# Kernel optimization log

Hardware: AMD Instinct MI355X
Metric: run time of the kernel (lower is better)

The kernel has to match this reference:

```python
"""Hybrid diffusion / flow-matching backbone layer over latent tokens with a context prefix.

Each layer is a single pre-RMSNorm, adaLN-modulated mixer sub-layer. Two token mixers run in
parallel on the same modulated input: (A) multi-head latent attention (low-rank compressed
q and kv, decoupled shared rotary key using 2-D axial rotary positions) and (B) 2-D
neighbourhood attention over the latent grid with a learned per-head relative-position bias.
Both draw their inputs from ONE combined input projection; each branch has a Mamba-style
SiLU gate path, is projected to D_MODEL, and the branches are merged by per-channel sigmoid
gates followed by one output projection. Context tokens pass through the same weights
(modulated by c_ctx), read only context; latent queries attend to their latent keys plus all
context keys in one softmax.

Inputs: x (BATCH, SEQ, D_MODEL), c (BATCH, D_MODEL), ctx (BATCH, CTX_LEN, D_MODEL),
        c_ctx (D_MODEL,), plus per-layer weights with a leading DEPTH axis.
Output: (BATCH, SEQ, D_MODEL) latent stream after the final RMSNorm.
"""
import jax, jax.numpy as jnp
from jax import lax
import numpy as np

D_MODEL = 1024
BATCH = 4
SEQ = 4096
DEPTH = 1

GRID_W = 64
CTX_LEN = 256
MLA_HEADS = 8
MLA_NOPE = 64
MLA_ROPE = 32
MLA_V = 64
Q_LORA = 256
KV_LORA = 128
MLA_WIDTH = MLA_HEADS * MLA_V
NA_HEADS = 8
NA_DIM = 64
NA_KR = 8
NA_KC = 16
NA_WIDTH = NA_HEADS * NA_DIM

ROPE_THETA = 10000.0
Q_BLOCK = 128
EPS = 1e-6

KV_SPLITS = (KV_LORA, MLA_ROPE, NA_WIDTH, NA_WIDTH)
Q_SPLITS = (Q_LORA, MLA_WIDTH, NA_WIDTH, NA_WIDTH, D_MODEL, D_MODEL)
KV_COLS = KV_LORA + MLA_ROPE + 2 * NA_WIDTH
IN_WIDTH = KV_COLS + Q_LORA + MLA_WIDTH + 2 * NA_WIDTH + 2 * D_MODEL


def rmsnorm(x, g):
    xf = x.astype(jnp.float32)
    y = xf * lax.rsqrt(jnp.mean(xf * xf, axis=-1, keepdims=True) + EPS)
    return (y * g.astype(jnp.float32)).astype(x.dtype)


def split_cols(p, sizes):
    idx = np.cumsum(np.array(sizes))[:-1].tolist()
    return jnp.split(p, idx, axis=-1)


def heads(t, n):
    b, s, _ = t.shape
    return t.reshape(b, s, n, -1)


def rope_1d(x, pos):
    half = x.shape[-1] // 2
    freqs = ROPE_THETA ** (-jnp.arange(half, dtype=jnp.float32) / half)
    ang = pos.astype(jnp.float32)[:, None] * freqs[None, :]
    cos = jnp.cos(ang)[None, :, None, :]
    sin = jnp.sin(ang)[None, :, None, :]
    x1 = x[..., :half].astype(jnp.float32)
    x2 = x[..., half:].astype(jnp.float32)
    out = jnp.concatenate([x1 * cos - x2 * sin, x2 * cos + x1 * sin], axis=-1)
    return out.astype(x.dtype)


def rope_2d(x, rows, cols):
    d = x.shape[-1] // 2
    return jnp.concatenate([rope_1d(x[..., :d], rows), rope_1d(x[..., d:], cols)], axis=-1)


def mla_q(cq, g_cq, w_uq):
    b, s, _ = cq.shape
    q = (rmsnorm(cq, g_cq) @ w_uq).reshape(b, s, MLA_HEADS, MLA_NOPE + MLA_ROPE)
    return q[..., :MLA_NOPE], q[..., MLA_NOPE:]


def mla_kv(ckv, g_ckv, w_ukv):
    b, s, _ = ckv.shape
    kv = (rmsnorm(ckv, g_ckv) @ w_ukv).reshape(b, s, MLA_HEADS, MLA_NOPE + MLA_V)
    return kv[..., :MLA_NOPE], kv[..., MLA_NOPE:]


def block_attention(q, k, v, scale):
    b, s, h, dk = q.shape
    dv = v.shape[-1]
    nb = s // Q_BLOCK
    qb = q.reshape(b, nb, Q_BLOCK, h, dk).transpose(1, 0, 2, 3, 4)

    def one(qblk):
        sc = jnp.einsum('bqhd,bkhd->bhqk', qblk, k, preferred_element_type=jnp.float32) * scale
        p = jax.nn.softmax(sc, axis=-1).astype(v.dtype)
        return jnp.einsum('bhqk,bkhd->bqhd', p, v)

    o = lax.map(one, qb)
    return o.transpose(1, 0, 2, 3, 4).reshape(b, s, h * dv)


def neighborhood_attention(q, k, v, kc, vc, rpb):
    b, s, h, d = q.shape
    rows = s // GRID_W
    kr = min(NA_KR, rows)
    qg = q.reshape(b, rows, GRID_W, h, d)
    kg = k.reshape(b, rows, GRID_W, h, d)
    vg = v.reshape(b, rows, GRID_W, h, d)
    col = jnp.arange(GRID_W)
    c_start = jnp.clip(col - NA_KC // 2, 0, GRID_W - NA_KC)
    c_idx = c_start[:, None] + jnp.arange(NA_KC)[None, :]
    c_off = c_idx - col[:, None] + (NA_KC - 1)
    scale = d ** -0.5

    def one_row(r):
        r_start = jnp.clip(r - kr // 2, 0, rows - kr)
        k_slab = lax.dynamic_slice_in_dim(kg, r_start, kr, axis=1)
        v_slab = lax.dynamic_slice_in_dim(vg, r_start, kr, axis=1)
        k_win = k_slab[:, :, c_idx]
        v_win = v_slab[:, :, c_idx]
        qr = lax.dynamic_index_in_dim(qg, r, axis=1, keepdims=False)
        r_off = r_start + jnp.arange(kr) - r + (NA_KR - 1)
        bias = rpb[:, r_off[:, None, None], c_off[None, :, :]]
        bias = bias.transpose(0, 2, 1, 3).reshape(h, GRID_W, kr * NA_KC).astype(jnp.float32)
        s_win = jnp.einsum('bwhd,brwchd->bhwrc', qr, k_win, preferred_element_type=jnp.float32)
        s_win = s_win.reshape(b, h, GRID_W, kr * NA_KC) * scale + bias[None]
        s_ctx = jnp.einsum('bwhd,blhd->bhwl', qr, kc, preferred_element_type=jnp.float32) * scale
        p = jax.nn.softmax(jnp.concatenate([s_win, s_ctx], axis=-1), axis=-1).astype(v.dtype)
        p_win = p[..., :kr * NA_KC].reshape(b, h, GRID_W, kr, NA_KC)
        p_ctx = p[..., kr * NA_KC:]
        return (jnp.einsum('bhwrc,brwchd->bwhd', p_win, v_win)
                + jnp.einsum('bhwl,blhd->bwhd', p_ctx, vc))

    o = lax.map(one_row, jnp.arange(rows))
    return o.transpose(1, 0, 2, 3, 4).reshape(b, s, h * d)


def setup_inputs(seed: int = 0) -> dict:
    key = jax.random.key(seed)
    ks = jax.random.split(key, 20)
    n = jax.random.normal
    D = D_MODEL
    return {
        "x": n(ks[0], (BATCH, SEQ, D), jnp.float32),
        "c": n(ks[1], (BATCH, D), jnp.float32),
        "ctx": n(ks[2], (BATCH, CTX_LEN, D), jnp.float32),
        "c_ctx": n(ks[3], (D,), jnp.float32),
        "w_mod": n(ks[4], (DEPTH, D, 3 * D), jnp.float32) * (0.5 * D ** -0.5),
        "b_mod": n(ks[5], (DEPTH, 3 * D), jnp.float32) * 0.01,
        "norm_g": 1.0 + 0.05 * n(ks[6], (DEPTH, D), jnp.float32),
        "w_in": n(ks[7], (DEPTH, D, IN_WIDTH), jnp.float32) * D ** -0.5,
        "g_cq": 1.0 + 0.05 * n(ks[8], (DEPTH, Q_LORA), jnp.float32),
        "w_uq": n(ks[9], (DEPTH, Q_LORA, MLA_HEADS * (MLA_NOPE + MLA_ROPE)), jnp.float32) * Q_LORA ** -0.5,
        "g_ckv": 1.0 + 0.05 * n(ks[10], (DEPTH, KV_LORA), jnp.float32),
        "w_ukv": n(ks[11], (DEPTH, KV_LORA, MLA_HEADS * (MLA_NOPE + MLA_V)), jnp.float32) * KV_LORA ** -0.5,
        "rpb": 0.02 * n(ks[12], (DEPTH, NA_HEADS, 2 * NA_KR - 1, 2 * NA_KC - 1), jnp.float32),
        "w_oa": n(ks[13], (DEPTH, MLA_WIDTH, D), jnp.float32) * MLA_WIDTH ** -0.5,
        "w_ob": n(ks[14], (DEPTH, NA_WIDTH, D), jnp.float32) * NA_WIDTH ** -0.5,
        "w_out": n(ks[15], (DEPTH, D, D), jnp.float32) * D ** -0.5,
        "final_g": 1.0 + 0.05 * n(ks[16], (D,), jnp.float32),
    }


def reference(x, c, ctx, c_ctx, w_mod, b_mod, norm_g, w_in, g_cq, w_uq, g_ckv, w_ukv,
              rpb, w_oa, w_ob, w_out, final_g):
    b, s, _ = x.shape
    t = jnp.arange(s)
    row_pos = t // GRID_W
    col_pos = t % GRID_W
    mla_scale = (MLA_NOPE + MLA_ROPE) ** -0.5
    na_scale = NA_DIM ** -0.5
    sc = jax.nn.silu(c)
    scc = jax.nn.silu(c_ctx)
    for i in range(DEPTH):
        last = i == DEPTH - 1
        shift, scale, gate = jnp.split((sc @ w_mod[i] + b_mod[i])[:, None, :], 3, axis=-1)
        shift_c, scale_c, gate_c = jnp.split(scc @ w_mod[i] + b_mod[i], 3, axis=-1)
        h = rmsnorm(x, norm_g[i]) * (1 + scale) + shift
        hc = rmsnorm(ctx, norm_g[i]) * (1 + scale_c) + shift_c

        ckv, kr, kb, vb, cq, za, qb, zb, ga, gb = split_cols(h @ w_in[i], KV_SPLITS + Q_SPLITS)
        if last:
            c_ckv, c_kr, c_kb, c_vb = split_cols(hc @ w_in[i][:, :KV_COLS], KV_SPLITS)
        else:
            (c_ckv, c_kr, c_kb, c_vb, c_cq, c_za, c_qb, c_zb, c_ga, c_gb) = split_cols(
                hc @ w_in[i], KV_SPLITS + Q_SPLITS)

        qa_n, qa_r = mla_q(cq, g_cq[i], w_uq[i])
        qa = jnp.concatenate([qa_n, rope_2d(qa_r, row_pos, col_pos)], axis=-1)
        ka_n, va = mla_kv(ckv, g_ckv[i], w_ukv[i])
        ka_r = rope_2d(kr[:, :, None, :], row_pos, col_pos)
        ka = jnp.concatenate([ka_n, jnp.broadcast_to(ka_r, ka_n.shape[:-1] + (MLA_ROPE,))], axis=-1)
        kca_n, vca = mla_kv(c_ckv, g_ckv[i], w_ukv[i])
        kca = jnp.concatenate(
            [kca_n, jnp.broadcast_to(c_kr[:, :, None, :], kca_n.shape[:-1] + (MLA_ROPE,))], axis=-1)
        oa = block_attention(qa, jnp.concatenate([ka, kca], axis=1),
                             jnp.concatenate([va, vca], axis=1), mla_scale)

        ob = neighborhood_attention(heads(qb, NA_HEADS), heads(kb, NA_HEADS), heads(vb, NA_HEADS),
                                    heads(c_kb, NA_HEADS), heads(c_vb, NA_HEADS), rpb[i])

        ya = (oa * jax.nn.silu(za)) @ w_oa[i]
        yb = (ob * jax.nn.silu(zb)) @ w_ob[i]
        y = (jax.nn.sigmoid(ga) * ya + jax.nn.sigmoid(gb) * yb) @ w_out[i]

        if not last:
            qca_n, qca_r = mla_q(c_cq, g_cq[i], w_uq[i])
            oca = block_attention(jnp.concatenate([qca_n, qca_r], axis=-1), kca, vca, mla_scale)
            ocb = block_attention(heads(c_qb, NA_HEADS), heads(c_kb, NA_HEADS),
                                  heads(c_vb, NA_HEADS), na_scale)
            yca = (oca * jax.nn.silu(c_za)) @ w_oa[i]
            ycb = (ocb * jax.nn.silu(c_zb)) @ w_ob[i]
            yc = (jax.nn.sigmoid(c_ga) * yca + jax.nn.sigmoid(c_gb) * ycb) @ w_out[i]
            ctx = ctx + gate_c * yc

        x = x + gate * y
    return rmsnorm(x, final_g)
```

## Files before the change

kernel.hip:

```cpp
#include <hip/hip_runtime.h>
#include <hip/hip_bf16.h>
#include <cstdio>
#include <cstdint>
#include <cmath>

#ifndef MK_N_LAUNCHES
#define MK_N_LAUNCHES 1
#endif

namespace pg8 {
#define PG8_LAS __attribute__((address_space(3)))
typedef unsigned short bf16_t;
typedef short bf16x8 __attribute__((ext_vector_type(8)));
typedef float f32x4 __attribute__((ext_vector_type(4)));
typedef unsigned u32x4 __attribute__((ext_vector_type(4)));
typedef unsigned u32x2 __attribute__((ext_vector_type(2)));
constexpr int BM = 256, BK = 64, HALF = 128, HTB = HALF * BK * 2  , STAGE_BYTES = 8 * HTB, NXCD = 8, WGM = 8;

__host__ __device__ __forceinline__ int lds_byte(int r, int c) { const int st = (r >> 4) * 2 + (c >> 5), rr = r & 15, cc = c & 31, ob = rr * 64 + cc * 2; return st * 1024 + (ob ^ (((ob >> 9) & 1) << 5)); }
__host__ __device__ __forceinline__ void stage_rc(int b, int& R, int& C) { const int st = b / 1024, sb = b % 1024, swz = sb ^ (((sb >> 9) & 1) << 5); R = (st >> 1) * 16 + swz / 64; C = (st & 1) * 32 + (swz % 64) / 2; }
__host__ __device__ __forceinline__ int perm32(int rho) { const int n = rho >> 4, i = rho & 15; return 8 * (i >> 2) + 4 * n + (i & 3); }

struct Unit { int ta, tb, kind; };
typedef float f32x2_cv __attribute__((ext_vector_type(2))); typedef __bf16 bf16x2_cv __attribute__((ext_vector_type(2)));
// ... 9 lines not shown
    for (int i = 0; i < 2; ++i) { int R, C; stage_rc(tid * 16 + i * 8192, R, C); const int Rb = Epi::PERM ? ((R & ~31) + perm32(R & 31)) : R;
        voffA[i] = (unsigned)(R * K + C) * 2u; voffB[i] = (unsigned)(Rb * K + C) * 2u; }
    const size_t kstep = (size_t)(BK * 2);
    const size_t hstep = (size_t)HALF * K * 2;
    const unsigned ldsw = (unsigned)wid * 1024u;
    const int aoff = lds_byte(wr * 64 + fr, fq * 8), boff = lds_byte(wc * 32 + fr, fq * 8);
#define PG8_SA(b, h) (((b) * 2 + (h)) * HTB)
#define PG8_SB(b, h) ((4 + (b) * 2 + (h)) * HTB)
#define PG8_STAGE(bufoff, gbase, voff) do { _Pragma("unroll") for (int _i = 0; _i < 2; ++_i) \
        __builtin_amdgcn_global_load_lds((const unsigned*)((const char*)(gbase) + (voff)[_i]), (PG8_LAS unsigned*)(lds + (bufoff) + ldsw + _i * 8192), 16, 0, 0); } while (0)
#define PG8_LDA(dst, b, h) do { _Pragma("unroll") for (int m = 0; m < 4; ++m) _Pragma("unroll") for (int k = 0; k < 2; ++k) dst[m][k] = *(const PG8_LAS bf16x8*)(lds + PG8_SA(b, h) + aoff + m * 2048 + k * 1024); } while (0)
#define PG8_LDB(dst, b, h) do { _Pragma("unroll") for (int n = 0; n < 2; ++n) _Pragma("unroll") for (int k = 0; k < 2; ++k) dst[n][k] = *(const PG8_LAS bf16x8*)(lds + PG8_SB(b, h) + boff + n * 2048 + k * 1024); } while (0)
#define PG8_MMA(ai, bj, At, Bt) do { __builtin_amdgcn_s_setprio(1); _Pragma("unroll") for (int m = 0; m < 4; ++m) _Pragma("unroll") for (int n = 0; n < 2; ++n) _Pragma("unroll") for (int k = 0; k < 2; ++k) \
        acc[ai][bj][m][n] = __builtin_amdgcn_mfma_f32_16x16x32_bf16(Bt[n][k], At[m][k], acc[ai][bj][m][n], 0, 0, 0); __builtin_amdgcn_s_setprio(0); } while (0)
#define PG8_WAIT_V(n) asm volatile("s_waitcnt vmcnt(" #n ")" ::: "memory")
#define PG8_WAIT_L(n) asm volatile("s_waitcnt lgkmcnt(" #n ")" ::: "memory")
#define PG8_BAR __builtin_amdgcn_s_barrier()
#define PG8_SCHED __builtin_amdgcn_sched_barrier(0)
    Unit cur, nxt; int ui = 0;
    if (!S.next(0, cur)) return;
    f32x4 acc[2][2][4][2];
#pragma unroll
    for (int a = 0; a < 2; ++a)
#pragma unroll
        for (int b = 0; b < 2; ++b)
#pragma unroll
            for (int m = 0; m < 4; ++m)
#pragma unroll
                for (int n = 0; n < 2; ++n) acc[a][b][m][n] = (f32x4){0.f, 0.f, 0.f, 0.f};
    bf16x8 At[4][2], B0[2][2], B1[2][2];
    const char* cA = S.aptr(cur); const char* cB = S.bptr(cur);
    if constexpr (SP2) {
        PG8_STAGE(PG8_SB(0, 0), cB, voffB); PG8_STAGE(PG8_SB(0, 1), cB + hstep, voffB); PG8_STAGE(PG8_SA(0, 0), cA, voffA); PG8_STAGE(PG8_SA(0, 1), cA + hstep, voffA);
        if (wr == 1) PG8_BAR;
        PG8_WAIT_V(2); PG8_BAR;
        PG8_STAGE(PG8_SB(1, 0), cB + kstep, voffB); PG8_STAGE(PG8_SA(1, 0), cA + kstep, voffA); PG8_STAGE(PG8_SB(1, 1), cB + hstep + kstep, voffB);
        PG8_WAIT_V(6); PG8_BAR;
    } else {
        PG8_STAGE(PG8_SB(0, 0), cB, voffB); PG8_STAGE(PG8_SA(0, 0), cA, voffA); PG8_STAGE(PG8_SB(0, 1), cB + hstep, voffB); PG8_STAGE(PG8_SA(0, 1), cA + hstep, voffA);
        if (wr == 1) PG8_BAR;
        PG8_WAIT_V(4); PG8_BAR;
        PG8_STAGE(PG8_SB(1, 0), cB + kstep, voffB); PG8_STAGE(PG8_SA(1, 0), cA + kstep, voffA); PG8_STAGE(PG8_SB(1, 1), cB + hstep + kstep, voffB);
        PG8_WAIT_V(6); PG8_BAR;
    }
    for (;;) {
        const bool has_next = S.next(ui + 1, nxt);
        const char* nA = has_next ? S.aptr(nxt) : cA; const char* nB = has_next ? S.bptr(nxt) : cB;
        for (int t = 0; t < nt; t += 2) {
            const bool last = (t == nt - 2);
            const char* a1 = cA + (size_t)(t + 1) * kstep;
            const char* a2 = last ? nA : cA + (size_t)(t + 2) * kstep; const char* b2 = last ? nB : cB + (size_t)(t + 2) * kstep;
            const char* a3 = a2 + kstep; const char* b3 = b2 + kstep;
            if constexpr (SP2) {
            PG8_LDB(B0, 0, 0); PG8_LDB(B1, 0, 1); PG8_SCHED; PG8_LDA(At, 0, 0); PG8_STAGE(PG8_SA(1, 1), a1 + hstep, voffA);
            PG8_WAIT_V(8); PG8_WAIT_L(0); PG8_BAR; PG8_MMA(0, 0, At, B0); PG8_MMA(0, 1, At, B1); PG8_BAR; PG8_SCHED;
            PG8_LDA(At, 0, 1); PG8_STAGE(PG8_SB(0, 0), b2, voffB); PG8_STAGE(PG8_SB(0, 1), b2 + hstep, voffB); PG8_STAGE(PG8_SA(0, 0), a2, voffA);
            PG8_WAIT_V(8); PG8_WAIT_L(0); PG8_BAR; PG8_MMA(1, 0, At, B0); PG8_MMA(1, 1, At, B1); PG8_BAR; PG8_SCHED;
            PG8_LDB(B0, 1, 0); PG8_LDB(B1, 1, 1); PG8_SCHED; PG8_LDA(At, 1, 0); PG8_STAGE(PG8_SA(0, 1), a2 + hstep, voffA);
            PG8_WAIT_V(8); PG8_WAIT_L(0); PG8_BAR; PG8_MMA(0, 0, At, B0); PG8_MMA(0, 1, At, B1); PG8_BAR; PG8_SCHED;
            PG8_LDA(At, 1, 1); PG8_STAGE(PG8_SB(1, 0), b3, voffB); PG8_STAGE(PG8_SB(1, 1), b3 + hstep, voffB); PG8_STAGE(PG8_SA(1, 0), a3, voffA);
            PG8_WAIT_V(8); PG8_WAIT_L(0); PG8_BAR; PG8_MMA(1, 0, At, B0); PG8_MMA(1, 1, At, B1); PG8_BAR; PG8_SCHED;
            } else {
            PG8_LDB(B0, 0, 0); PG8_SCHED; PG8_LDA(At, 0, 0); PG8_STAGE(PG8_SA(1, 1), a1 + hstep, voffA);
            PG8_WAIT_L(8); PG8_BAR; PG8_WAIT_L(0); PG8_MMA(0, 0, At, B0); PG8_BAR; PG8_SCHED;
            PG8_LDB(B1, 0, 1); PG8_STAGE(PG8_SB(0, 0), b2, voffB);
            PG8_BAR; PG8_WAIT_L(0); PG8_MMA(0, 1, At, B1); PG8_BAR;
            PG8_LDA(At, 0, 1); PG8_STAGE(PG8_SA(0, 0), a2, voffA);
            PG8_BAR; PG8_WAIT_L(0); PG8_MMA(1, 0, At, B0); PG8_BAR; PG8_SCHED;
            PG8_STAGE(PG8_SB(0, 1), b2 + hstep, voffB);
            PG8_WAIT_V(6); PG8_BAR; PG8_MMA(1, 1, At, B1); PG8_BAR;
            PG8_LDB(B0, 1, 0); PG8_SCHED; PG8_LDA(At, 1, 0); PG8_STAGE(PG8_SA(0, 1), a2 + hstep, voffA);
            PG8_WAIT_L(8); PG8_BAR; PG8_WAIT_L(0); PG8_MMA(0, 0, At, B0); PG8_BAR; PG8_SCHED;
            PG8_LDB(B1, 1, 1); PG8_STAGE(PG8_SB(1, 0), b3, voffB);
            PG8_BAR; PG8_WAIT_L(0); PG8_MMA(0, 1, At, B1); PG8_BAR;
            PG8_LDA(At, 1, 1); PG8_STAGE(PG8_SA(1, 0), a3, voffA);
            PG8_BAR; PG8_WAIT_L(0); PG8_MMA(1, 0, At, B0); PG8_BAR; PG8_SCHED;
            PG8_STAGE(PG8_SB(1, 1), b3 + hstep, voffB);
            PG8_WAIT_V(6); PG8_BAR; PG8_MMA(1, 1, At, B1); PG8_BAR;
            }
        }
        if constexpr (ALIGN_EPI) { if (wr == 0) PG8_BAR; }
        if constexpr (!Epi::AFTER_DRAIN) { E(acc, cur, wr, wc, fr, fq); }
        if (!has_next) break;
#pragma unroll
        for (int a = 0; a < 2; ++a)
#pragma unroll
            for (int b = 0; b < 2; ++b)
#pragma unroll
                for (int m = 0; m < 4; ++m)
#pragma unroll
                    for (int n = 0; n < 2; ++n) acc[a][b][m][n] = (f32x4){0.f, 0.f, 0.f, 0.f};
        cur = nxt; cA = nA; cB = nB; ++ui;
        if constexpr (ALIGN_EPI) { if (wr == 1) PG8_BAR; }
    }
    PG8_WAIT_V(0);
    if constexpr (!ALIGN_EPI) { if (wr == 0) PG8_BAR; }
    PG8_BAR;
    if constexpr (Epi::AFTER_DRAIN) { E.fused(acc, cur, wr, wc, fr, fq, lds, wid, lane); }
#undef PG8_SA
#undef PG8_SB
#undef PG8_STAGE
#undef PG8_LDA
#undef PG8_LDB
#undef PG8_MMA
#undef PG8_WAIT_V
#undef PG8_WAIT_L
#undef PG8_BAR
#undef PG8_SCHED
}
}


constexpr int NWAVES = 8;
constexpr int DM = 1024, NB = 4, SEQ = 4096, CTXL = 256, TK = SEQ + CTXL;
constexpr int MLAT = NB * SEQ, MCTX = NB * CTXL, MALL = MLAT + MCTX;
constexpr int INW = 5024, NIN = 5120;
constexpr int NH = 8;
constexpr float EPS = 1e-6f;
constexpr float LOG2E = 1.4426950408889634f;
constexpr float MLA_C2 = 0.10206207261596577f * LOG2E;
constexpr float NA_C2 = 0.125f * LOG2E;

constexpr size_t MiB = 1u << 20;
constexpr size_t WS_CTL = 0, CTL_ZERO_BYTES = 64 * 1024;
constexpr size_t WS_WIN = 2 * MiB;
constexpr size_t WS_WUQ = 12 * MiB;
constexpr size_t WS_WUKV = 12 * MiB + 512 * 1024;
constexpr size_t WS_WOA = 13 * MiB, WS_WOB = 14 * MiB, WS_WOUT = 15 * MiB;
constexpr size_t WS_MOD = 17 * MiB;
constexpr size_t WS_ROPE = 17 * MiB + 256 * 1024;
constexpr size_t WS_SSQQ = 17 * MiB + 512 * 1024;
constexpr size_t WS_SSQKV = 18 * MiB;
constexpr size_t WS_SSQO = 18 * MiB + 512 * 1024;
constexpr size_t WS_H = 20 * MiB;
constexpr size_t WS_QA = 20 * MiB;
constexpr size_t WS_T0 = 54 * MiB;
constexpr size_t WS_CQ = 63 * MiB;
constexpr size_t WS_KB = 71 * MiB;
constexpr size_t WS_VBT = 88 * MiB;
constexpr size_t WS_M = 71 * MiB;
constexpr size_t WS_QB = 105 * MiB;
constexpr size_t WS_SZA = 121 * MiB;
constexpr size_t WS_SZB = 137 * MiB;
constexpr size_t WS_SGA = 153 * MiB;
constexpr size_t WS_SGB = 185 * MiB;
constexpr size_t WS_END = 217 * MiB;
constexpr size_t DO_KA = 0, DO_VAT = 26 * MiB;
constexpr int CW_BAR = 1024;

constexpr int RING_BYTES = 131072, MISC_OFF = RING_BYTES + 320, LDS_BYTES = 147456;

#define GAS __attribute__((address_space(1)))
#define LAS __attribute__((address_space(3)))
typedef unsigned short bf16;
typedef unsigned v4u __attribute__((ext_vector_type(4)));
typedef unsigned v2u __attribute__((ext_vector_type(2)));
typedef float f32x4 __attribute__((ext_vector_type(4)));
typedef float f32x16 __attribute__((ext_vector_type(16)));
typedef short bf16x8 __attribute__((ext_vector_type(8)));
typedef short s16x4 __attribute__((ext_vector_type(4)));
__device__ __forceinline__ unsigned f2bf(float f) { unsigned u = __builtin_bit_cast(unsigned, f); return (u + 0x7fffu + ((u >> 16) & 1u)) >> 16; }
__device__ __forceinline__ unsigned pk2(float lo, float hi) { return f2bf(lo) | (f2bf(hi) << 16); }
__device__ __forceinline__ float bf_lo(unsigned w) { return __builtin_bit_cast(float, w << 16); }
__device__ __forceinline__ float bf_hi(unsigned w) { return __builtin_bit_cast(float, w & 0xffff0000u); }
__device__ __forceinline__ float fast_rcp(float x) { return __builtin_amdgcn_rcpf(x); }
__device__ __forceinline__ float sigmoidf_(float x) { return fast_rcp(1.f + __builtin_amdgcn_exp2f(-x * LOG2E)); }
__device__ __forceinline__ float siluf_(float x) { return x * sigmoidf_(x); }
#define XB_TMO      128
#define XB_XCNT(j)  (256  + 64 * (j))
#define XB_XSUB(j)  (1280 + 64 * (j))
#define XB_XGEN(j)  (2304 + 64 * (j))
#define XB_TOP      3328
#define XB_TOPGEN   3392
#define XCD_BAR_WORDS 3456
// ... 148 lines not shown
#pragma unroll
                for (int j = 0; j < 12; ++j) acc[b][j] += s[b] * w[j];
        }
#pragma unroll
        for (int b = 0; b < 5; ++b)
#pragma unroll
            for (int j = 0; j < 12; ++j) { const float v = wave_sum(acc[b][j]); if (lane == 0) red[wave * 60 + b * 12 + j] = v; }
        __syncthreads();
        if (tid < 60) { float v = 0.f;
#pragma unroll
            for (int w8 = 0; w8 < 8; ++w8) v += red[w8 * 60 + tid];
            const int b = tid / 12, j = tid % 12;
            ((float*)(ws + WS_MOD))[b * 3072 + c0 + j] = v + P.b_mod[c0 + j]; }
        __syncthreads();
    }
}

__device__ __forceinline__ void p1_hconv(const Ptrs& P, int lane, int wave, int G) {
    const int gw = blockIdx.x * NWAVES + wave, NGW = G * NWAVES;
    const float* MOD = (const float*)(P.ws + WS_MOD);
    bf16* H = (bf16*)(P.ws + WS_H);
    for (int row = gw; row < MALL; row += NGW) {
        const float* xr = row < MLAT ? P.x + (size_t)row * DM : P.ctx + (size_t)(row - MLAT) * DM;
        const int mb = row < MLAT ? (row >> 12) : 4;
        const f32x4* x4 = (const f32x4*)xr + lane;
        f32x4 v[4]; float s = 0.f;
#pragma unroll
        for (int j = 0; j < 4; ++j) { v[j] = x4[64 * j]; s += (v[j][0] * v[j][0] + v[j][1] * v[j][1]) + (v[j][2] * v[j][2] + v[j][3] * v[j][3]); }
        const float rstd = 1.0f / sqrtf(wave_sum(s) * (1.f / DM) + EPS);
        const f32x4* g4 = (const f32x4*)P.norm_g + lane;
        const f32x4* sh4 = (const f32x4*)(MOD + mb * 3072) + lane;
        const f32x4* sc4 = (const f32x4*)(MOD + mb * 3072 + 1024) + lane;
        unsigned long long* o8 = (unsigned long long*)(H + (size_t)row * DM) + lane;
#pragma unroll
        for (int j = 0; j < 4; ++j) {
            const f32x4 g = g4[64 * j], sh = sh4[64 * j], sc = sc4[64 * j];
            f32x4 h;
#pragma unroll
            for (int e = 0; e < 4; ++e) h[e] = (v[j][e] * rstd * g[e]) * (1.f + sc[e]) + sh[e];
            o8[64 * j] = (unsigned long long)pk2(h[0], h[1]) | ((unsigned long long)pk2(h[2], h[3]) << 32);
        }
    }
}

using pg8::Unit;
using pg8::cvt_pk_bf16;
__device__ __forceinline__ v4u pack8(const f32x4& a, const f32x4& b) { v4u w; w.x = cvt_pk_bf16(a[0], a[1]); w.y = cvt_pk_bf16(a[2], a[3]); w.z = cvt_pk_bf16(b[0], b[1]); w.w = cvt_pk_bf16(b[2], b[3]); return w; }

__device__ __forceinline__ void rope8(float (&v)[8], int fq, int t, const float2* tab) {
    const int pos = (fq < 2) ? (t >> 6) : (t & 63);
    const float sgn = (fq & 1) ? 1.f : -1.f;
#pragma unroll
    for (int i = 0; i < 8; ++i) { const float pv = __shfl_xor(v[i], 16); const float2 cs = tab[pos * 8 + i]; v[i] = v[i] * cs.x + sgn * pv * cs.y; }
}

struct SchedG1 {
    int G, c; const char* H; const char* W;
    static constexpr size_t TS = (size_t)256 * 1024 * 2;
    __device__ __forceinline__ bool next(int i, Unit& u) const {
        const int L = i * G + c; if (L >= 1280) return false;
        int pm, pn;
        tile_remap(L, 64, 20, pm, pn);
        if (pn == 3 || pn == 4) { u.kind = 1; u.ta = pn; u.tb = pm; } else { u.kind = 0; u.ta = pm; u.tb = pn; }
        return true;
    }
    __device__ __forceinline__ const char* aptr(const Unit& u) const { return (u.kind == 1 ? W : H) + (size_t)u.ta * TS; }
    __device__ __forceinline__ const char* bptr(const Unit& u) const { return (u.kind == 1 ? H : W) + (size_t)u.tb * TS; }
};
struct SchedG1C {
    int nC, c; const char* H; const char* W;
    static constexpr size_t TS = (size_t)256 * 1024 * 2;
    __device__ __forceinline__ bool next(int i, Unit& u) const {
        if (c >= nC) return false;
        const int k = i * nC + c; if (k >= 20) return false;
        const int pm = 64 + k / 5, pn = k % 5;
        if (pn == 3 || pn == 4) { u.kind = 1; u.ta = pn; u.tb = pm; } else { u.kind = 0; u.ta = pm; u.tb = pn; }
        return true;
    }
    __device__ __forceinline__ const char* aptr(const Unit& u) const { return (u.kind == 1 ? W : H) + (size_t)u.ta * TS; }
    __device__ __forceinline__ const char* bptr(const Unit& u) const { return (u.kind == 1 ? H : W) + (size_t)u.tb * TS; }
};
struct EpiG1 {
    static constexpr bool PERM = true, AFTER_DRAIN = false;
    unsigned char* ws; unsigned char* dout;
    __device__ __forceinline__ void operator()(const f32x4 (&acc)[2][2][4][2], const Unit& u, int wr, int wc, int fr, int fq) const {
        using pg8::HALF;
        if (u.kind == 1) {
            bf16* VBT = (bf16*)(ws + WS_VBT);
#pragma unroll
            for (int bj = 0; bj < 2; ++bj) {
                int b, t; row_bt(256 * u.tb + HALF * bj + 32 * wc + 8 * fq, b, t);
#pragma unroll
                for (int ai = 0; ai < 2; ++ai)
#pragma unroll
                    for (int m = 0; m < 4; ++m) { const int vc = 256 * (u.ta - 3) + HALF * ai + 64 * wr + 16 * m + fr, h = vc >> 6, dv = vc & 63;
                        *(v4u*)(VBT + ((size_t)((b * NH + h) * 64 + dv)) * TK + t) = pack8(acc[ai][bj][m][0], acc[ai][bj][m][1]); }
            }
            return;
        }
        const int pn = u.tb;
        const float2* tab = (const float2*)(ws + WS_ROPE);
#pragma unroll
        for (int ai = 0; ai < 2; ++ai)
#pragma unroll
            for (int m = 0; m < 4; ++m) {
                const int row = 256 * u.ta + HALF * ai + 64 * wr + 16 * m + fr; int b, t; row_bt(row, b, t);
                float qq = 0.f;
#pragma unroll
                for (int bj = 0; bj < 2; ++bj) {
                    const int col = HALF * bj + 32 * wc + 8 * fq;
                    const f32x4 v0 = acc[ai][bj][m][0], v1 = acc[ai][bj][m][1];
                    if (pn == 0) {
                        *(v4u*)((bf16*)(ws + WS_T0) + (size_t)row * 256 + col) = pack8(v0, v1);
                        if (bj == 0) { float q = (v0[0] * v0[0] + v0[1] * v0[1]) + (v0[2] * v0[2] + v0[3] * v0[3]) + (v1[0] * v1[0] + v1[1] * v1[1]) + (v1[2] * v1[2] + v1[3] * v1[3]);
                            q += __shfl_xor(q, 16); q += __shfl_xor(q, 32); if (fq == 0) ((float*)(ws + WS_SSQKV))[row * 4 + wc] = q; }
                        else if (wc == 0) {
                            float v[8] = {v0[0], v0[1], v0[2], v0[3], v1[0], v1[1], v1[2], v1[3]};
                            if (u.ta < 64) rope8(v, fq, t, tab);
                            v4u w; w.x = cvt_pk_bf16(v[0], v[1]); w.y = cvt_pk_bf16(v[2], v[3]); w.z = cvt_pk_bf16(v[4], v[5]); w.w = cvt_pk_bf16(v[6], v[7]);
                            bf16* KA = (bf16*)(dout + DO_KA);
#pragma unroll
                            for (int h = 0; h < NH; ++h) *(v4u*)(KA + ((size_t)(b * NH + h) * TK + t) * 96 + 64 + 8 * fq) = w;
                        }
                    } else if (pn <= 2) {
                        const int kc = 256 * (pn - 1) + col, h = kc >> 6, d = kc & 63;
                        *(v4u*)((bf16*)(ws + WS_KB) + ((size_t)(b * NH + h) * TK + t) * 64 + d) = pack8(v0, v1);
                    } else if (pn == 5) {
                        *(v4u*)((bf16*)(ws + WS_CQ) + (size_t)row * 256 + col) = pack8(v0, v1);
                        qq += (v0[0] * v0[0] + v0[1] * v0[1]) + (v0[2] * v0[2] + v0[3] * v0[3]) + (v1[0] * v1[0] + v1[1] * v1[1]) + (v1[2] * v1[2] + v1[3] * v1[3]);
                    } else if (pn <= 7 || (pn >= 10 && pn <= 11)) {
                        bf16* dst = (bf16*)(ws + (pn <= 7 ? WS_SZA : WS_SZB)) + (size_t)row * 512 + 256 * (pn <= 7 ? pn - 6 : pn - 10) + col;
                        f32x4 a, c2;
#pragma unroll
                        for (int e = 0; e < 4; ++e) { a[e] = siluf_(v0[e]); c2[e] = siluf_(v1[e]); }
                        *(v4u*)dst = pack8(a, c2);
                    } else if (pn <= 9) {
                        const int qc = 256 * (pn - 8) + col, h = qc >> 6, d = qc & 63;
                        *(v4u*)((bf16*)(ws + WS_QB) + ((size_t)(b * NH + h) * SEQ + t) * 64 + d) = pack8(v0 * NA_C2, v1 * NA_C2);
                    } else {
                        bf16* dst = (bf16*)(ws + (pn <= 15 ? WS_SGA : WS_SGB)) + (size_t)row * 1024 + 256 * (pn <= 15 ? pn - 12 : pn - 16) + col;
                        f32x4 a, c2;
#pragma unroll
                        for (int e = 0; e < 4; ++e) { a[e] = sigmoidf_(v0[e]); c2[e] = sigmoidf_(v1[e]); }
                        *(v4u*)dst = pack8(a, c2);
                    }
                }
                if (pn == 5) { qq += __shfl_xor(qq, 16); qq += __shfl_xor(qq, 32); if (fq == 0) ((float*)(ws + WS_SSQQ))[row * 4 + wc] = qq; }
            }
    }
};

struct SchedG23 {
    int first, cnt, c; const char* wsb;
    static constexpr size_t TS = (size_t)256 * 256 * 2;
    __device__ __forceinline__ bool next(int i, Unit& u) const {
        if (c < first) return false;
        const int L = i * cnt + (c - first); if (L >= 448) return false;
        if (L < 192) { u.kind = 0; u.ta = L % 64; u.tb = L / 64; return true; }
        const int k = L - 192, pm = k % 64, pn = k / 64;
        if (pn < 2) { u.kind = 1; u.ta = pm; u.tb = pn; } else { u.kind = 2; u.ta = pn; u.tb = pm; }
        return true;
    }
    __device__ __forceinline__ const char* aptr(const Unit& u) const { const size_t o = (u.kind == 0) ? WS_CQ : (u.kind == 1) ? WS_T0 : WS_WUKV; return wsb + o + (size_t)u.ta * TS; }
    __device__ __forceinline__ const char* bptr(const Unit& u) const { const size_t o = (u.kind == 0) ? WS_WUQ : (u.kind == 1) ? WS_WUKV : WS_T0; return wsb + o + (size_t)u.tb * TS; }
};
struct EpiG23 {
    static constexpr bool PERM = true, AFTER_DRAIN = false;
    unsigned char* ws; unsigned char* dout;
    __device__ __forceinline__ void operator()(const f32x4 (&acc)[2][2][4][2], const Unit& u, int wr, int wc, int fr, int fq) const {
        using pg8::HALF;
        const float* SSQKV = (const float*)(ws + WS_SSQKV);
        if (u.kind == 2) {
            bf16* VAT = (bf16*)(dout + DO_VAT);
#pragma unroll
            for (int bj = 0; bj < 2; ++bj) {
                const int tok0 = 256 * u.tb + HALF * bj + 32 * wc + 8 * fq; int b, t; row_bt(tok0, b, t);
                float rs[8];
                { const f32x4 ss = *(const f32x4*)(SSQKV + (size_t)(tok0 + (fr & 7)) * 4); const float mine = 1.0f / sqrtf(((ss[0] + ss[1]) + (ss[2] + ss[3])) * (1.f / 128.f) + EPS);
#pragma unroll
                  for (int i = 0; i < 8; ++i) rs[i] = __shfl(mine, (fq << 4) + i); }
#pragma unroll
                for (int ai = 0; ai < 2; ++ai)
#pragma unroll
                    for (int m = 0; m < 4; ++m) { const int vc = 256 * (u.ta - 2) + HALF * ai + 64 * wr + 16 * m + fr, h = vc >> 6, dv = vc & 63;
                        f32x4 a = acc[ai][bj][m][0], c2 = acc[ai][bj][m][1];
#pragma unroll
                        for (int e = 0; e < 4; ++e) { a[e] *= rs[e]; c2[e] *= rs[4 + e]; }
                        *(v4u*)(VAT + ((size_t)((b * NH + h) * 64 + dv)) * TK + t) = pack8(a, c2); }
            }
            return;
        }
        const float2* tab = (const float2*)(ws + WS_ROPE);
#pragma unroll
        for (int ai = 0; ai < 2; ++ai)
#pragma unroll
            for (int m = 0; m < 4; ++m) {
                const int row = 256 * u.ta + HALF * ai + 64 * wr + 16 * m + fr; int b, t; row_bt(row, b, t);
                if (u.kind == 0) {
                    const f32x4 ss = *(const f32x4*)((const float*)(ws + WS_SSQQ) + (size_t)row * 4);
                    const float f = MLA_C2 / sqrtf(((ss[0] + ss[1]) + (ss[2] + ss[3])) * (1.f / 256.f) + EPS);
                    bf16* QA = (bf16*)(ws + WS_QA);
#pragma unroll
                    for (int bj = 0; bj < 2; ++bj) {
                        const f32x4 v0 = acc[ai][bj][m][0] * f, v1 = acc[ai][bj][m][1] * f;
                        if (u.tb < 2) { const int qc = 256 * u.tb + HALF * bj + 32 * wc + 8 * fq, h = qc >> 6, d = qc & 63;
                            *(v4u*)(QA + ((size_t)(b * NH + h) * SEQ + t) * 96 + d) = pack8(v0, v1);
                        } else { const int h = 4 * bj + wc;
                            float v[8] = {v0[0], v0[1], v0[2], v0[3], v1[0], v1[1], v1[2], v1[3]};
                            rope8(v, fq, t, tab);
                            v4u w; w.x = cvt_pk_bf16(v[0], v[1]); w.y = cvt_pk_bf16(v[2], v[3]); w.z = cvt_pk_bf16(v[4], v[5]); w.w = cvt_pk_bf16(v[6], v[7]);
                            *(v4u*)(QA + ((size_t)(b * NH + h) * SEQ + t) * 96 + 64 + 8 * fq) = w; }
                    }
                } else {
                    const f32x4 ss = *(const f32x4*)(SSQKV + (size_t)row * 4);
                    const float f = 1.0f / sqrtf(((ss[0] + ss[1]) + (ss[2] + ss[3])) * (1.f / 128.f) + EPS);
                    bf16* KA = (bf16*)(dout + DO_KA);
#pragma unroll
                    for (int bj = 0; bj < 2; ++bj) { const int kc = 256 * u.tb + HALF * bj + 32 * wc + 8 * fq, h = kc >> 6, d = kc & 63;
                        *(v4u*)(KA + ((size_t)(b * NH + h) * TK + t) * 96 + d) = pack8(acc[ai][bj][m][0] * f, acc[ai][bj][m][1] * f); }
                }
            }
    }
};

struct SchedG23C {
    int nC, c; const char* wsb;
    static constexpr size_t TS = (size_t)256 * 256 * 2;
    __device__ __forceinline__ bool next(int i, Unit& u) const {
        if (c >= nC) return false;
        const int k = i * nC + c; if (k >= 16) return false;
        if (k < 8) { u.kind = 1; u.ta = 64 + (k >> 1); u.tb = k & 1; } else { const int kk = k - 8; u.kind = 2; u.ta = 2 + (kk >> 2); u.tb = 64 + (kk & 3); }
        return true;
    }
    __device__ __forceinline__ const char* aptr(const Unit& u) const { const size_t o = (u.kind == 1) ? WS_T0 : WS_WUKV; return wsb + o + (size_t)u.ta * TS; }
    __device__ __forceinline__ const char* bptr(const Unit& u) const { const size_t o = (u.kind == 1) ? WS_WUKV : WS_T0; return wsb + o + (size_t)u.tb * TS; }
};
struct SchedG4 {
    int G, c; const char* OA; const char* OB; const char* WOA; const char* WOB;
    static constexpr size_t TS = (size_t)256 * 512 * 2;
    __device__ __forceinline__ bool next(int j, Unit& u) const {
        const int tile = c + (j >> 1) * G; if (tile >= 256) return false;
        tile_remap(tile, 64, 4, u.ta, u.tb); u.kind = j & 1; return true;
    }
    __device__ __forceinline__ const char* aptr(const Unit& u) const { return (u.kind ? OB : OA) + (size_t)u.ta * TS; }
    __device__ __forceinline__ const char* bptr(const Unit& u) const { return (u.kind ? WOB : WOA) + (size_t)u.tb * TS; }
};
struct EpiG4 {
    static constexpr bool PERM = true, AFTER_DRAIN = false;
    unsigned char* ws; float* scratch;
    __device__ __forceinline__ void operator()(const f32x4 (&acc)[2][2][4][2], const Unit& u, int wr, int wc, int fr, int fq) const {
        using pg8::HALF;
        const bf16* SG = (const bf16*)(ws + (u.kind ? WS_SGB : WS_SGA));
        bf16* Mb = (bf16*)(ws + WS_M);
#pragma unroll
        for (int ai = 0; ai < 2; ++ai) {
            v4u g[4][2], t1[4][2];
#pragma unroll
            for (int m = 0; m < 4; ++m)
#pragma unroll
                for (int bj = 0; bj < 2; ++bj) {
                    const size_t off = (size_t)(256 * u.ta + HALF * ai + 64 * wr + 16 * m + fr) * 1024 + 256 * u.tb + HALF * bj + 32 * wc + 8 * fq;
                    g[m][bj] = *(const v4u*)(SG + off);
                    if (u.kind) t1[m][bj] = *(const v4u*)(Mb + off); else t1[m][bj] = (v4u){0u, 0u, 0u, 0u};
                }
#pragma unroll
            for (int m = 0; m < 4; ++m)
#pragma unroll
                for (int bj = 0; bj < 2; ++bj) {
                    const size_t off = (size_t)(256 * u.ta + HALF * ai + 64 * wr + 16 * m + fr) * 1024 + 256 * u.tb + HALF * bj + 32 * wc + 8 * fq;
                    const v4u gg = g[m][bj], tt = t1[m][bj];
                    f32x4 v0 = acc[ai][bj][m][0], v1 = acc[ai][bj][m][1];
                    v0[0] = v0[0] * bf_lo(gg.x) + bf_lo(tt.x); v0[1] = v0[1] * bf_hi(gg.x) + bf_hi(tt.x); v0[2] = v0[2] * bf_lo(gg.y) + bf_lo(tt.y); v0[3] = v0[3] * bf_hi(gg.y) + bf_hi(tt.y);
                    v1[0] = v1[0] * bf_lo(gg.z) + bf_lo(tt.z); v1[1] = v1[1] * bf_hi(gg.z) + bf_hi(tt.z); v1[2] = v1[2] * bf_lo(gg.w) + bf_lo(tt.w); v1[3] = v1[3] * bf_hi(gg.w) + bf_hi(tt.w);
                    *(v4u*)(Mb + off) = pack8(v0, v1);
                }
        }
    }
};

struct SchedG5 {
    int G, c; const char* M; const char* W;
    static constexpr size_t TS = (size_t)256 * 1024 * 2;
    __device__ __forceinline__ bool next(int i, Unit& u) const { const int L = i * G + c; if (L >= 256) return false; tile_remap(L, 64, 4, u.ta, u.tb); u.kind = 0; return true; }
    __device__ __forceinline__ const char* aptr(const Unit& u) const { return M + (size_t)u.ta * TS; }
    __device__ __forceinline__ const char* bptr(const Unit& u) const { return W + (size_t)u.tb * TS; }
};
struct EpiG5 {
    static constexpr bool PERM = true, AFTER_DRAIN = false;
    unsigned char* ws; const float* x; float* out;
    __device__ __forceinline__ void operator()(const f32x4 (&acc)[2][2][4][2], const Unit& u, int wr, int wc, int fr, int fq) const {
        using pg8::HALF;
        const float* MOD = (const float*)(ws + WS_MOD) + ((256 * u.ta) >> 12) * 3072 + 2048;
        f32x4 gt[2][2];
#pragma unroll
        for (int bj = 0; bj < 2; ++bj) { const int col = 256 * u.tb + HALF * bj + 32 * wc + 8 * fq; gt[bj][0] = *(const f32x4*)(MOD + col); gt[bj][1] = *(const f32x4*)(MOD + col + 4); }
#pragma unroll
        for (int ai = 0; ai < 2; ++ai) {
            f32x4 xa[4][2][2];
#pragma unroll
            for (int m = 0; m < 4; ++m)
#pragma unroll
                for (int bj = 0; bj < 2; ++bj) {
                    const size_t off = (size_t)(256 * u.ta + HALF * ai + 64 * wr + 16 * m + fr) * 1024 + 256 * u.tb + HALF * bj + 32 * wc + 8 * fq;
                    xa[m][bj][0] = *(const f32x4*)(x + off); xa[m][bj][1] = *(const f32x4*)(x + off + 4);
                }
#pragma unroll
            for (int m = 0; m < 4; ++m) {
                const int row = 256 * u.ta + HALF * ai + 64 * wr + 16 * m + fr;
                float q = 0.f;
#pragma unroll
                for (int bj = 0; bj < 2; ++bj) {
                    const size_t off = (size_t)row * 1024 + 256 * u.tb + HALF * bj + 32 * wc + 8 * fq;
                    const f32x4 o0 = xa[m][bj][0] + gt[bj][0] * acc[ai][bj][m][0], o1 = xa[m][bj][1] + gt[bj][1] * acc[ai][bj][m][1];
                    *(f32x4*)(out + off) = o0; *(f32x4*)(out + off + 4) = o1;
                    q += (o0[0] * o0[0] + o0[1] * o0[1]) + (o0[2] * o0[2] + o0[3] * o0[3]) + (o1[0] * o1[0] + o1[1] * o1[1]) + (o1[2] * o1[2] + o1[3] * o1[3]);
                }
                q += __shfl_xor(q, 16); q += __shfl_xor(q, 32);
                if (fq == 0) ((float*)(ws + WS_SSQO))[(size_t)row * 16 + u.tb * 4 + wc] = q;
            }
        }
    }
};

constexpr int CW_PANEL = 8192;
struct EpiG5F {
    static constexpr bool PERM = true, AFTER_DRAIN = true;
    unsigned char* ws; const float* x; float* out; const float* final_g;
    __device__ __forceinline__ void operator()(const f32x4 (&)[2][2][4][2], const Unit&, int, int, int, int) const {}
    __device__ __forceinline__ void fused(f32x4 (&acc)[2][2][4][2], const Unit& u, int wr, int wc, int fr, int fq, LAS unsigned char* lds, int wid, int lane) const {
        using pg8::HALF;
        const float* MOD = (const float*)(ws + WS_MOD) + ((256 * u.ta) >> 12) * 3072 + 2048;
        LAS float* Pq = (LAS float*)lds;
        LAS float* Sr = (LAS float*)(lds + 4096);
        float* slots = (float*)(ws + WS_SSQO);
        unsigned* cnt = (unsigned*)(ws + WS_CTL) + CW_PANEL + 64 * u.ta;
        f32x4 gt[2][2];
#pragma unroll
        for (int bj = 0; bj < 2; ++bj) { const int col = 256 * u.tb + HALF * bj + 32 * wc + 8 * fq; gt[bj][0] = *(const f32x4*)(MOD + col); gt[bj][1] = *(const f32x4*)(MOD + col + 4); }
#pragma unroll
        for (int ai = 0; ai < 2; ++ai) {
            f32x4 xa[4][2][2];
#pragma unroll
            for (int m = 0; m < 4; ++m)
#pragma unroll
                for (int bj = 0; bj < 2; ++bj) {
                    const size_t off = (size_t)(256 * u.ta + HALF * ai + 64 * wr + 16 * m + fr) * 1024 + 256 * u.tb + HALF * bj + 32 * wc + 8 * fq;
                    xa[m][bj][0] = *(const f32x4*)(x + off); xa[m][bj][1] = *(const f32x4*)(x + off + 4);
                }
#pragma unroll
            for (int m = 0; m < 4; ++m) {
                float q = 0.f;
#pragma unroll
                for (int bj = 0; bj < 2; ++bj) {
                    const f32x4 o0 = xa[m][bj][0] + gt[bj][0] * acc[ai][bj][m][0], o1 = xa[m][bj][1] + gt[bj][1] * acc[ai][bj][m][1];
                    acc[ai][bj][m][0] = o0; acc[ai][bj][m][1] = o1;
                    q += (o0[0] * o0[0] + o0[1] * o0[1]) + (o0[2] * o0[2] + o0[3] * o0[3]) + (o1[0] * o1[0] + o1[1] * o1[1]) + (o1[2] * o1[2] + o1[3] * o1[3]);
                }
                q += __shfl_xor(q, 16); q += __shfl_xor(q, 32);
                if (fq == 0) Pq[(HALF * ai + 64 * wr + 16 * m + fr) * 4 + wc] = q;
            }
        }
        asm volatile("s_waitcnt lgkmcnt(0)" ::: "memory"); __builtin_amdgcn_s_barrier(); asm volatile("" ::: "memory");
        const int row = wid * 32 + (lane & 31);
        if (lane < 32) { const float t = (Pq[row * 4 + 0] + Pq[row * 4 + 1]) + (Pq[row * 4 + 2] + Pq[row * 4 + 3]);
            __hip_atomic_store(slots + (size_t)(256 * u.ta + row) * 16 + 4 * u.tb, t, __ATOMIC_RELAXED, __HIP_MEMORY_SCOPE_AGENT); }
        asm volatile("s_waitcnt vmcnt(0)" ::: "memory");
        if (lane == 0) __hip_atomic_fetch_add(cnt, 1u, __ATOMIC_RELAXED, __HIP_MEMORY_SCOPE_AGENT);
        if (wid == 0) {
            unsigned spins = 0;
            while ((unsigned)__builtin_amdgcn_readfirstlane(__hip_atomic_load(cnt, __ATOMIC_RELAXED, __HIP_MEMORY_SCOPE_AGENT)) < 32u) { __builtin_amdgcn_s_sleep(2); if (++spins > (1u << 22)) break; }
            __builtin_amdgcn_fence(__ATOMIC_ACQUIRE, "agent");
        }
        asm volatile("s_waitcnt vmcnt(0) lgkmcnt(0)" ::: "memory"); __builtin_amdgcn_s_barrier(); asm volatile("" ::: "memory");
        if (lane < 32) { const float* sl = slots + (size_t)(256 * u.ta + row) * 16; float t = 0.f;
#pragma unroll
            for (int k = 0; k < 4; ++k) t += __hip_atomic_load(sl + 4 * k, __ATOMIC_RELAXED, __HIP_MEMORY_SCOPE_AGENT);
            Sr[row] = 1.0f / sqrtf(t * (1.f / DM) + EPS); }
        asm volatile("s_waitcnt vmcnt(0) lgkmcnt(0)" ::: "memory"); __builtin_amdgcn_s_barrier(); asm volatile("" ::: "memory");
        f32x4 fg[2][2];
#pragma unroll
        for (int bj = 0; bj < 2; ++bj) { const int col = 256 * u.tb + HALF * bj + 32 * wc + 8 * fq; fg[bj][0] = *(const f32x4*)(final_g + col); fg[bj][1] = *(const f32x4*)(final_g + col + 4); }
#pragma unroll
        for (int ai = 0; ai < 2; ++ai)
#pragma unroll
            for (int m = 0; m < 4; ++m) { const int r = HALF * ai + 64 * wr + 16 * m + fr; const float rs = Sr[r];
#pragma unroll
                for (int bj = 0; bj < 2; ++bj) { const size_t off = (size_t)(256 * u.ta + r) * 1024 + 256 * u.tb + HALF * bj + 32 * wc + 8 * fq;
                    *(f32x4*)(out + off) = acc[ai][bj][m][0] * rs * fg[bj][0]; *(f32x4*)(out + off + 4) = acc[ai][bj][m][1] * rs * fg[bj][1]; } }
    }
};

__device__ __forceinline__ void p7_final(const Ptrs& P, int lane, int wave, int G) {
    const int gw = blockIdx.x * NWAVES + wave, NGW = G * NWAVES;
    const float* SSQO = (const float*)(P.ws + WS_SSQO);
    for (int row = gw; row < MLAT; row += NGW) {
        float s = 0.f;
        { const f32x4* p = (const f32x4*)(SSQO + (size_t)row * 16); const f32x4 a = p[0], b = p[1], c = p[2], d = p[3];
          s = ((a[0] + a[1]) + (a[2] + a[3])) + ((b[0] + b[1]) + (b[2] + b[3])) + ((c[0] + c[1]) + (c[2] + c[3])) + ((d[0] + d[1]) + (d[2] + d[3])); }
        const float rstd = 1.0f / sqrtf(s * (1.f / DM) + EPS);
        f32x4* o4 = (f32x4*)(P.out + (size_t)row * DM) + lane;
        const f32x4* g4 = (const f32x4*)P.final_g + lane;
#pragma unroll
        for (int j = 0; j < 4; ++j) { f32x4 v = o4[64 * j]; const f32x4 g = g4[64 * j]; v = v * rstd * g; o4[64 * j] = v; }
    }
}

__device__ __forceinline__ int crow(int r, int hi) { return (r & 3) + 8 * (r >> 2) + 4 * hi; }
__device__ __forceinline__ float half_max(float v) { const auto rr = __builtin_amdgcn_permlane32_swap(__float_as_uint(v), __float_as_uint(v), false, false); return fmaxf(__uint_as_float(rr[0]), __uint_as_float(rr[1])); }
__device__ __forceinline__ float half_sum(float v) { const auto rr = __builtin_amdgcn_permlane32_swap(__float_as_uint(v), __float_as_uint(v), false, false); return __uint_as_float(rr[0]) + __uint_as_float(rr[1]); }
// ... 479 lines not shown
```

Measured before the change: 698.5 us.

## Accumulate gated branch projections in registers instead of round-tripping through memory

The G4 stage computes sigmoid(ga)*ya + sigmoid(gb)*yb as two GEMM units. Previously the first unit wrote its gated result to memory and the second read it back. Now the accumulator is kept across the unit pair: the first unit rescales acc by sga/sgb, the second GEMM accumulates on top, and the epilogue multiplies everything by sgb once. This removes one bf16 store and load of the M buffer. In exchange it needs a per-element reciprocal, requires both units of a pair to run back to back on the same workgroup, and clamps the sigmoid gate away from zero, which slightly changes numerics.

```diff
diff --git a/kernel.hip b/kernel.hip
--- a/kernel.hip
+++ b/kernel.hip
@@ -115,6 +115,7 @@
         if constexpr (ALIGN_EPI) { if (wr == 0) PG8_BAR; }
         if constexpr (!Epi::AFTER_DRAIN) { E(acc, cur, wr, wc, fr, fq); }
         if (!has_next) break;
+        if (!E.keep(cur)) {
 #pragma unroll
         for (int a = 0; a < 2; ++a)
 #pragma unroll
@@ -123,6 +124,7 @@
                 for (int m = 0; m < 4; ++m)
 #pragma unroll
                     for (int n = 0; n < 2; ++n) acc[a][b][m][n] = (f32x4){0.f, 0.f, 0.f, 0.f};
+        }
         cur = nxt; cA = nA; cB = nB; ++ui;
         if constexpr (ALIGN_EPI) { if (wr == 1) PG8_BAR; }
     }
@@ -437,6 +439,7 @@
 };
 struct EpiG1 {
     static constexpr bool PERM = true, AFTER_DRAIN = false;
+    __device__ __forceinline__ bool keep(const Unit&) const { return false; }
     unsigned char* ws; unsigned char* dout;
     __device__ __forceinline__ void operator()(const f32x4 (&acc)[2][2][4][2], const Unit& u, int wr, int wc, int fr, int fq) const {
         using pg8::HALF;
@@ -496,7 +499,7 @@
                         bf16* dst = (bf16*)(ws + (pn <= 15 ? WS_SGA : WS_SGB)) + (size_t)row * 1024 + 256 * (pn <= 15 ? pn - 12 : pn - 16) + col;
                         f32x4 a, c2;
 #pragma unroll
-                        for (int e = 0; e < 4; ++e) { a[e] = sigmoidf_(v0[e]); c2[e] = sigmoidf_(v1[e]); }
+                        for (int e = 0; e < 4; ++e) { a[e] = fmaxf(sigmoidf_(v0[e]), 1e-18f); c2[e] = fmaxf(sigmoidf_(v1[e]), 1e-18f); }
                         *(v4u*)dst = pack8(a, c2);
                     }
                 }
@@ -521,6 +524,7 @@
 };
 struct EpiG23 {
     static constexpr bool PERM = true, AFTER_DRAIN = false;
+    __device__ __forceinline__ bool keep(const Unit&) const { return false; }
     unsigned char* ws; unsigned char* dout;
     __device__ __forceinline__ void operator()(const f32x4 (&acc)[2][2][4][2], const Unit& u, int wr, int wc, int fr, int fq) const {
         using pg8::HALF;
@@ -603,31 +607,40 @@
 struct EpiG4 {
     static constexpr bool PERM = true, AFTER_DRAIN = false;
     unsigned char* ws; float* scratch;
-    __device__ __forceinline__ void operator()(const f32x4 (&acc)[2][2][4][2], const Unit& u, int wr, int wc, int fr, int fq) const {
+    __device__ __forceinline__ bool keep(const Unit& u) const { return u.kind == 0; }
+    __device__ __forceinline__ void operator()(f32x4 (&acc)[2][2][4][2], const Unit& u, int wr, int wc, int fr, int fq) const {
         using pg8::HALF;
-        const bf16* SG = (const bf16*)(ws + (u.kind ? WS_SGB : WS_SGA));
+        const bf16* SGA = (const bf16*)(ws + WS_SGA); const bf16* SGB = (const bf16*)(ws + WS_SGB);
         bf16* Mb = (bf16*)(ws + WS_M);
 #pragma unroll
         for (int ai = 0; ai < 2; ++ai) {
-            v4u g[4][2], t1[4][2];
+            v4u ga[4][2], gb[4][2];
 #pragma unroll
             for (int m = 0; m < 4; ++m)
 #pragma unroll
                 for (int bj = 0; bj < 2; ++bj) {
                     const size_t off = (size_t)(256 * u.ta + HALF * ai + 64 * wr + 16 * m + fr) * 1024 + 256 * u.tb + HALF * bj + 32 * wc + 8 * fq;
-                    g[m][bj] = *(const v4u*)(SG + off);
-                    if (u.kind) t1[m][bj] = *(const v4u*)(Mb + off); else t1[m][bj] = (v4u){0u, 0u, 0u, 0u};
+                    gb[m][bj] = *(const v4u*)(SGB + off);
+                    if (u.kind == 0) ga[m][bj] = *(const v4u*)(SGA + off); else ga[m][bj] = (v4u){0u, 0u, 0u, 0u};
                 }
 #pragma unroll
             for (int m = 0; m < 4; ++m)
 #pragma unroll
                 for (int bj = 0; bj < 2; ++bj) {
-                    const size_t off = (size_t)(256 * u.ta + HALF * ai + 64 * wr + 16 * m + fr) * 1024 + 256 * u.tb + HALF * bj + 32 * wc + 8 * fq;
-                    const v4u gg = g[m][bj], tt = t1[m][bj];
+                    const v4u A = ga[m][bj], B = gb[m][bj];
+                    const float sb[8] = {bf_lo(B.x), bf_hi(B.x), bf_lo(B.y), bf_hi(B.y), bf_lo(B.z), bf_hi(B.z), bf_lo(B.w), bf_hi(B.w)};
                     f32x4 v0 = acc[ai][bj][m][0], v1 = acc[ai][bj][m][1];
-                    v0[0] = v0[0] * bf_lo(gg.x) + bf_lo(tt.x); v0[1] = v0[1] * bf_hi(gg.x) + bf_hi(tt.x); v0[2] = v0[2] * bf_lo(gg.y) + bf_lo(tt.y); v0[3] = v0[3] * bf_hi(gg.y) + bf_hi(tt.y);
-                    v1[0] = v1[0] * bf_lo(gg.z) + bf_lo(tt.z); v1[1] = v1[1] * bf_hi(gg.z) + bf_hi(tt.z); v1[2] = v1[2] * bf_lo(gg.w) + bf_lo(tt.w); v1[3] = v1[3] * bf_hi(gg.w) + bf_hi(tt.w);
-                    *(v4u*)(Mb + off) = pack8(v0, v1);
+                    if (u.kind == 0) {
+                        const float sa[8] = {bf_lo(A.x), bf_hi(A.x), bf_lo(A.y), bf_hi(A.y), bf_lo(A.z), bf_hi(A.z), bf_lo(A.w), bf_hi(A.w)};
+#pragma unroll
+                        for (int e = 0; e < 4; ++e) { v0[e] *= sa[e] * fast_rcp(sb[e]); v1[e] *= sa[4 + e] * fast_rcp(sb[4 + e]); }
+                        acc[ai][bj][m][0] = v0; acc[ai][bj][m][1] = v1;
+                    } else {
+                        const size_t off = (size_t)(256 * u.ta + HALF * ai + 64 * wr + 16 * m + fr) * 1024 + 256 * u.tb + HALF * bj + 32 * wc + 8 * fq;
+#pragma unroll
+                        for (int e = 0; e < 4; ++e) { v0[e] *= sb[e]; v1[e] *= sb[4 + e]; }
+                        *(v4u*)(Mb + off) = pack8(v0, v1);
+                    }
                 }
         }
     }
@@ -642,6 +655,7 @@
 };
 struct EpiG5 {
     static constexpr bool PERM = true, AFTER_DRAIN = false;
+    __device__ __forceinline__ bool keep(const Unit&) const { return false; }
     unsigned char* ws; const float* x; float* out;
     __device__ __forceinline__ void operator()(const f32x4 (&acc)[2][2][4][2], const Unit& u, int wr, int wc, int fr, int fq) const {
         using pg8::HALF;
@@ -680,6 +694,7 @@
 constexpr int CW_PANEL = 8192;
 struct EpiG5F {
     static constexpr bool PERM = true, AFTER_DRAIN = true;
+    __device__ __forceinline__ bool keep(const Unit&) const { return false; }
     unsigned char* ws; const float* x; float* out; const float* final_g;
     __device__ __forceinline__ void operator()(const f32x4 (&)[2][2][4][2], const Unit&, int, int, int, int) const {}
     __device__ __forceinline__ void fused(f32x4 (&acc)[2][2][4][2], const Unit& u, int wr, int wc, int fr, int fq, LAS unsigned char* lds, int wid, int lane) const {
```

Result: no change. 688.8 us (-1.4%).
